# Performance work log

Measured on AMD Instinct MI355X. Metric: run time of the kernel, lower is better.

## Reference

```python
import jax, jax.numpy as jnp
from jax import lax
import numpy as np

D_MODEL = 2048
BATCH = 2
SEQ = 4096
DEPTH = 1
DEC_BATCH = 8
DEC_SEQ = 1
PAST_LEN = 16384
PAGE_SIZE = 128

HEAD_DIM = 128
N_MIX_HEADS = D_MODEL // HEAD_DIM
SB_HEADS = N_MIX_HEADS // 2
GDN_HEADS = N_MIX_HEADS - SB_HEADS
SB_WIDTH = SB_HEADS * HEAD_DIM
GDN_WIDTH = GDN_HEADS * HEAD_DIM
MIX_WIDTH = SB_WIDTH + GDN_WIDTH
SB_BLOCK = 128
SB_SCALE = HEAD_DIM ** -0.5
SB_LOGIT_BIAS_INIT = -8.0
GDN_CONV = 4
GDN_CONV_CH = 3 * GDN_WIDTH
GDN_CHUNK = 64
D_FF = ((8 * D_MODEL // 3 + 127) // 128) * 128
FFN_CONV = 3
PLE_DIM = 256
EPS = 1e-6

O_SB_Q = 0
O_SB_K = O_SB_Q + SB_WIDTH
O_SB_V = O_SB_K + SB_WIDTH
O_GDN_QKV = O_SB_V + SB_WIDTH
O_GDN_Z = O_GDN_QKV + GDN_CONV_CH
O_GDN_A = O_GDN_Z + GDN_WIDTH
O_GDN_B = O_GDN_A + GDN_HEADS
IN_COLS = O_GDN_B + GDN_HEADS


def rms_norm(x, w):
    x32 = x.astype(jnp.float32)
    y = x32 * lax.rsqrt(jnp.mean(x32 * x32, axis=-1, keepdims=True) + EPS)
    return (y * w.astype(jnp.float32)).astype(x.dtype)


def l2_normalize(x):
    return x * lax.rsqrt(jnp.sum(x * x, axis=-1, keepdims=True) + 1e-6)


def causal_dwconv(xh, w):
    width = w.shape[0]
    t = xh.shape[1] - (width - 1)
    y = xh[:, 0:t] * w[0]
    for j in range(1, width):
        y = y + xh[:, j:j + t] * w[j]
    return y.astype(xh.dtype)


def sb_block(q_blk, k, v, logit_bias, q_start):
    tq, tk = q_blk.shape[1], k.shape[1]
    z = (jnp.einsum('bqhd,bkhd->bhqk', q_blk, k).astype(jnp.float32) * SB_SCALE
         + logit_bias.astype(jnp.float32)[None, :, None, None])
    qpos = q_start + jnp.arange(tq)
    kpos = jnp.arange(tk)
    valid = kpos[None, :] < qpos[:, None]
    log_beta = jax.nn.log_sigmoid(z)
    log_1m_beta = jnp.where(valid, log_beta - z, 0.0)
    between = lax.cumsum(log_1m_beta, axis=3, reverse=True) - log_1m_beta
    a = jnp.where(valid, jnp.exp(log_beta + between), 0.0)
    return jnp.einsum('bhqk,bkhd->bqhd', a.astype(v.dtype), v)


def sb_attention(q, k, v, logit_bias, q_offset):
    tq, tk = q.shape[1], k.shape[1]
    outs = []
    for start in range(0, tq, SB_BLOCK):
        stop = min(start + SB_BLOCK, tq)
        kend = min(tk, q_offset + stop)
        outs.append(sb_block(q[:, start:stop], k[:, :kend], v[:, :kend], logit_bias,
                             q_offset + start))
    return jnp.concatenate(outs, axis=1)


def to_chunks(x):
    b, tp, h = x.shape[:3]
    x = x.reshape((b, tp // GDN_CHUNK, GDN_CHUNK, h) + x.shape[3:])
    return jnp.moveaxis(x, (1, 3), (0, 2))


def gdn_chunked(q, k, v, g, beta, s0):
    b, t, h, dv = v.shape
    pad = (-t) % GDN_CHUNK
    if pad:
        padt = lambda a: jnp.pad(a, [(0, 0), (0, pad)] + [(0, 0)] * (a.ndim - 2))
        q, k, v, g, beta = padt(q), padt(k), padt(v), padt(g), padt(beta)
    q, k, v, g, beta = to_chunks(q), to_chunks(k), to_chunks(v), to_chunks(g), to_chunks(beta)
    gc = jnp.cumsum(g, axis=-1)
    kb = k * beta[..., None]
    vb = v * beta[..., None]
    idx = jnp.arange(GDN_CHUNK)
    tri = idx[:, None] >= idx[None, :]
    strict = idx[:, None] > idx[None, :]
    diff = gc[..., :, None] - gc[..., None, :]
    decay = jnp.where(tri, jnp.exp(jnp.where(tri, diff, 0.0)), 0.0)
    low = jnp.where(strict, jnp.einsum('nbhcd,nbhsd->nbhcs', kb, k) * decay, 0.0)
    unit_low = low + jnp.eye(GDN_CHUNK, dtype=low.dtype)
    rhs = jnp.concatenate([vb, kb * jnp.exp(gc)[..., None]], axis=-1)
    sol = lax.linalg.triangular_solve(unit_low, rhs, left_side=True, lower=True,
                                      unit_diagonal=True)
    u, w = sol[..., :dv], sol[..., dv:]
    qk = jnp.einsum('nbhcd,nbhsd->nbhcs', q, k) * decay

    def step(s, inp):
        q_i, k_i, u_i, w_i, qk_i, gc_i = inp
        v_new = u_i - jnp.einsum('bhcd,bhde->bhce', w_i, s)
        o_i = (jnp.einsum('bhcd,bhde->bhce', q_i * jnp.exp(gc_i)[..., None], s)
               + jnp.einsum('bhcs,bhse->bhce', qk_i, v_new))
        g_last = gc_i[..., -1:]
        s = (s * jnp.exp(g_last)[..., None]
             + jnp.einsum('bhcd,bhce->bhde', k_i * jnp.exp(g_last - gc_i)[..., None], v_new))
        return s, o_i

    s_final, o = lax.scan(step, s0, (q, k, u, w, qk, gc))
    o = jnp.moveaxis(o, (0, 2), (1, 3)).reshape(b, -1, h, dv)[:, :t]
    return o, s_final


def layer_forward(x, p, k_past, v_past, gdn_conv_hist, gdn_s0, ffn_conv_hist, q_offset,
                  attn_norm, w_in, sb_logit_bias, sb_out_norm, gdn_conv_w, gdn_a_log,
                  gdn_dt_bias, gdn_out_norm, w_out, ffn_norm, w_ffn_gate, w_ffn_up,
                  ffn_conv_w, w_ffn_down, ple_norm, w_ple_gate, w_ple_proj):
    b, t, _ = x.shape
    f32 = jnp.float32
    a = rms_norm(x, attn_norm)
    proj = a @ w_in

    sb_q = proj[..., O_SB_Q:O_SB_Q + SB_WIDTH].reshape(b, t, SB_HEADS, HEAD_DIM)
    sb_k = proj[..., O_SB_K:O_SB_K + SB_WIDTH].reshape(b, t, SB_HEADS, HEAD_DIM)
    sb_v = proj[..., O_SB_V:O_SB_V + SB_WIDTH].reshape(b, t, SB_HEADS, HEAD_DIM)
    if k_past is None:
        k_all, v_all = sb_k, sb_v
    else:
        k_all = jnp.concatenate([k_past.astype(sb_k.dtype), sb_k], axis=1)
        v_all = jnp.concatenate([v_past.astype(sb_v.dtype), sb_v], axis=1)
    o_sb = rms_norm(sb_attention(sb_q, k_all, v_all, sb_logit_bias, q_offset), sb_out_norm)

    conv_in = proj[..., O_GDN_QKV:O_GDN_QKV + GDN_CONV_CH]
    hist = jnp.concatenate([gdn_conv_hist.astype(conv_in.dtype), conv_in], axis=1)
    new_gdn_conv = hist[:, hist.shape[1] - (GDN_CONV - 1):]
    c = jax.nn.silu(causal_dwconv(hist, gdn_conv_w).astype(f32))
    gq = c[..., 0:GDN_WIDTH].reshape(b, t, GDN_HEADS, HEAD_DIM)
    gk = c[..., GDN_WIDTH:2 * GDN_WIDTH].reshape(b, t, GDN_HEADS, HEAD_DIM)
    gv = c[..., 2 * GDN_WIDTH:3 * GDN_WIDTH].reshape(b, t, GDN_HEADS, HEAD_DIM)
    gq = l2_normalize(gq) * (HEAD_DIM ** -0.5)
    gk = l2_normalize(gk)
    a_in = proj[..., O_GDN_A:O_GDN_A + GDN_HEADS].astype(f32)
    g = -jnp.exp(gdn_a_log.astype(f32)) * jax.nn.softplus(a_in + gdn_dt_bias.astype(f32))
    beta = jax.nn.sigmoid(proj[..., O_GDN_B:O_GDN_B + GDN_HEADS].astype(f32))
    o_gdn, s_new = gdn_chunked(gq, gk, gv, g, beta, gdn_s0.astype(f32))
    z = proj[..., O_GDN_Z:O_GDN_Z + GDN_WIDTH].reshape(b, t, GDN_HEADS, HEAD_DIM).astype(f32)
    o_gdn = rms_norm(o_gdn, gdn_out_norm) * jax.nn.silu(z)

    mix = jnp.concatenate([o_sb.reshape(b, t, SB_WIDTH).astype(x.dtype),
                           o_gdn.reshape(b, t, GDN_WIDTH).astype(x.dtype)], axis=-1)
    h = x + mix @ w_out

    f = rms_norm(h, ffn_norm)
    gate_pre = f @ w_ffn_gate
    ghist = jnp.concatenate([ffn_conv_hist.astype(gate_pre.dtype), gate_pre], axis=1)
    new_ffn_conv = ghist[:, ghist.shape[1] - (FFN_CONV - 1):]
    gate = causal_dwconv(ghist, ffn_conv_w)
    h = h + (jax.nn.silu(gate) * (f @ w_ffn_up)) @ w_ffn_down

    ple_gate = jax.nn.sigmoid(rms_norm(h, ple_norm) @ w_ple_gate)
    h = h + (p @ w_ple_proj) * ple_gate
    return h, sb_k, sb_v, new_gdn_conv, s_new.astype(gdn_s0.dtype), new_ffn_conv


def setup_inputs(seed: int = 0) -> dict:
    key = jax.random.key(seed)
    ks = jax.random.split(key, 32)
    f32 = jnp.float32
    n_pages = PAST_LEN // PAGE_SIZE
    n_pool = (DEC_BATCH * n_pages * 5) // 4

    def nrm(k, shape, scale=1.0):
        return jax.random.normal(k, shape, f32) * scale

    def gain(k, shape):
        return 1.0 + 0.01 * jax.random.normal(k, shape, f32)

    page_table = jax.random.permutation(ks[0], n_pool)[:DEC_BATCH * n_pages]
    page_table = page_table.reshape(DEC_BATCH, n_pages).astype(jnp.int32)
    dt = jnp.exp(jax.random.uniform(ks[1], (DEPTH, GDN_HEADS), f32,
                                    float(np.log(1e-3)), float(np.log(1e-1))))
    gdn_dt_bias = dt + jnp.log(-jnp.expm1(-dt))
    gdn_a_log = jnp.log(jax.random.uniform(ks[2], (DEPTH, GDN_HEADS), f32, 1.0, 16.0))
    return {
        'x_prompt': nrm(ks[3], (BATCH, SEQ, D_MODEL)),
        'x_sample': nrm(ks[4], (DEC_BATCH, DEC_SEQ, D_MODEL)),
        'cache_sb_k': nrm(ks[5], (DEPTH, n_pool, PAGE_SIZE, SB_HEADS, HEAD_DIM)),
        'cache_sb_v': nrm(ks[6], (DEPTH, n_pool, PAGE_SIZE, SB_HEADS, HEAD_DIM)),
        'page_table': page_table,
        'state_gdn_conv': nrm(ks[7], (DEPTH, DEC_BATCH, GDN_CONV - 1, GDN_CONV_CH)),
        'state_gdn_rec': nrm(ks[8], (DEPTH, DEC_BATCH, GDN_HEADS, HEAD_DIM, HEAD_DIM), 0.1),
        'state_ffn_conv': nrm(ks[9], (DEPTH, DEC_BATCH, FFN_CONV - 1, D_FF)),
        'p_prompt': nrm(ks[10], (DEPTH, BATCH, SEQ, PLE_DIM)),
        'p_sample': nrm(ks[11], (DEPTH, DEC_BATCH, DEC_SEQ, PLE_DIM)),
        'attn_norm': gain(ks[12], (DEPTH, D_MODEL)),
        'w_in': nrm(ks[13], (DEPTH, D_MODEL, IN_COLS), D_MODEL ** -0.5),
        'sb_logit_bias': SB_LOGIT_BIAS_INIT + 0.1 * jax.random.normal(ks[27], (DEPTH, SB_HEADS), f32),
        'sb_out_norm': gain(ks[14], (DEPTH, HEAD_DIM)),
        'gdn_conv_w': nrm(ks[15], (DEPTH, GDN_CONV, GDN_CONV_CH), GDN_CONV ** -0.5),
        'gdn_a_log': gdn_a_log,
        'gdn_dt_bias': gdn_dt_bias,
        'gdn_out_norm': gain(ks[16], (DEPTH, HEAD_DIM)),
        'w_out': nrm(ks[17], (DEPTH, MIX_WIDTH, D_MODEL), MIX_WIDTH ** -0.5),
        'ffn_norm': gain(ks[18], (DEPTH, D_MODEL)),
        'w_ffn_gate': nrm(ks[19], (DEPTH, D_MODEL, D_FF), D_MODEL ** -0.5),
        'w_ffn_up': nrm(ks[20], (DEPTH, D_MODEL, D_FF), D_MODEL ** -0.5),
        'ffn_conv_w': nrm(ks[21], (DEPTH, FFN_CONV, D_FF), FFN_CONV ** -0.5),
        'w_ffn_down': nrm(ks[22], (DEPTH, D_FF, D_MODEL), D_FF ** -0.5),
        'ple_norm': gain(ks[23], (DEPTH, D_MODEL)),
        'w_ple_gate': nrm(ks[24], (DEPTH, D_MODEL, D_MODEL), D_MODEL ** -0.5),
        'w_ple_proj': nrm(ks[25], (DEPTH, PLE_DIM, D_MODEL), PLE_DIM ** -0.5),
        'final_norm': gain(ks[26], (D_MODEL,)),
    }


def reference(x_prompt, x_sample, cache_sb_k, cache_sb_v, page_table, state_gdn_conv,
              state_gdn_rec, state_ffn_conv, p_prompt, p_sample, attn_norm, w_in,
              sb_logit_bias, sb_out_norm, gdn_conv_w, gdn_a_log, gdn_dt_bias, gdn_out_norm,
              w_out, ffn_norm, w_ffn_gate, w_ffn_up, ffn_conv_w, w_ffn_down, ple_norm,
              w_ple_gate, w_ple_proj, final_norm):
    bp = x_prompt.shape[0]
    bs = x_sample.shape[0]
    past_len = page_table.shape[1] * cache_sb_k.shape[2]
# ... rest of the reference not shown
```

## Files before the change

kernel.hip:

```cpp
#include <hip/hip_runtime.h>
#include <cstdio>
#include <cstdint>

#ifndef MK_N_LAUNCHES
#define MK_N_LAUNCHES 1
#endif

namespace pg8 {
#define PG8_LAS __attribute__((address_space(3)))
typedef unsigned short bf16_t;
typedef short bf16x8 __attribute__((ext_vector_type(8)));
typedef float f32x4 __attribute__((ext_vector_type(4)));
typedef unsigned u32x4 __attribute__((ext_vector_type(4)));
constexpr int BM = 256, BK = 64, HALF = 128, HTB = HALF * BK * 2  , STAGE_BYTES = 8 * HTB, NXCD = 8, WGM = 8;

__host__ __device__ __forceinline__ int lds_byte(int r, int c) { const int st = (r >> 4) * 2 + (c >> 5), rr = r & 15, cc = c & 31, ob = rr * 64 + cc * 2; return st * 1024 + (ob ^ (((ob >> 9) & 1) << 5)); }
__host__ __device__ __forceinline__ void stage_rc(int b, int& R, int& C) { const int st = b / 1024, sb = b % 1024, swz = sb ^ (((sb >> 9) & 1) << 5); R = (st >> 1) * 16 + swz / 64; C = (st & 1) * 32 + (swz % 64) / 2; }
__host__ __device__ __forceinline__ int perm32(int rho) { const int n = rho >> 4, i = rho & 15; return 8 * (i >> 2) + 4 * n + (i & 3); }

struct Unit { int pm, pn; };
struct Gemm { const bf16_t* A; const bf16_t* Bt; int M, N, K; };

struct StaticOrder {
    int nM, nN, nwg, G, c;
// ... 349 lines not shown
constexpr size_t WS_PB = WS_XN + (size_t)M * D * 2;
constexpr size_t WS_Q = WS_PB + (size_t)M * PLE * 2;
constexpr size_t WS_K = WS_Q + (size_t)M * SBW * 2;
constexpr size_t WS_V = WS_K + (size_t)M * SBW * 2;
constexpr size_t WS_CIN = WS_V + (size_t)M * SBW * 2;
constexpr size_t WS_Z = WS_CIN + (size_t)M * CONVCH * 2;
constexpr size_t WS_G = WS_Z + (size_t)M * GW * 2;
constexpr size_t WS_BETA = WS_G + (size_t)M * NH * 4;
constexpr size_t WS_GQ = WS_BETA + (size_t)M * NH * 4;
constexpr size_t WS_GK = WS_GQ + (size_t)M * GW * 4;
constexpr size_t WS_GV = WS_GK + (size_t)M * GW * 4;
constexpr size_t WS_GO = WS_GV + (size_t)M * GW * 4;
constexpr size_t WS_GSF = WS_GO;
constexpr size_t WS_MIX = WS_GO + (size_t)M * GW * 4;
constexpr size_t WS_H1 = WS_MIX + (size_t)M * D * 2;
constexpr size_t WS_H1B = WS_H1 + (size_t)M * D * 4;
constexpr size_t WS_ACT = WS_H1B + (size_t)M * D * 2;
constexpr size_t WS_TAIL = WS_ACT + (size_t)M * DFF * 2;
constexpr size_t WS_FIXG = WS_TAIL + (size_t)32 * 2 * DFF * 4;
constexpr size_t WS_FIXU = WS_FIXG + (size_t)32 * 2 * DFF * 4;
constexpr size_t WS_H2 = WS_FIXU + (size_t)32 * 2 * DFF * 4;
constexpr size_t WS_H2B = WS_H2 + (size_t)M * D * 4;
constexpr size_t WS_PP = WS_H2B + (size_t)M * D * 2;
constexpr size_t WS_S = WS_PP + (size_t)M * D * 4;
constexpr size_t S_A = 0;
constexpr size_t S_PROJ = S_A + MS * D;
constexpr size_t S_GQ = S_PROJ + MS * IN_COLS;
constexpr size_t S_GK = S_GQ + MS * GW;
constexpr size_t S_GV = S_GK + MS * GW;
constexpr size_t S_G = S_GV + MS * GW;
constexpr size_t S_BETA = S_G + 64;
constexpr size_t S_GO = S_BETA + 64;
constexpr size_t S_PART = S_GO + MS * GW;
constexpr int DSEG = 32, DPART = 132;
constexpr size_t S_MIX = S_PART + (size_t)MS * NH * DSEG * DPART;
constexpr size_t S_H1 = S_MIX + MS * D;
constexpr size_t S_GP = S_H1 + MS * D;
constexpr size_t S_UP = S_GP + MS * DFF;
constexpr size_t S_ACT = S_UP + MS * DFF;
constexpr size_t S_H2 = S_ACT + MS * DFF;
constexpr size_t S_PG = S_H2 + MS * D;
constexpr size_t S_PP = S_PG + MS * D;
constexpr size_t S_END = S_PP + MS * D;
constexpr size_t WS_GREC = ((WS_S + S_END * 4 + 4095) / 4096) * 4096;
constexpr size_t WS_GEG = WS_GREC + (size_t)16 * 64 * 73728;
constexpr size_t WS_DUMMY = WS_GEG + 16 * 64 * 4;
constexpr size_t WS_END = WS_DUMMY + (size_t)M * 4;

constexpr int RING_OFF = 0, RING_BYTES = 131072;
constexpr int HALO_OFF = RING_BYTES;
constexpr int LDSCTL_OFF = 151552, MISC_OFF = LDSCTL_OFF + 320;
constexpr int LDS_BYTES = 155648;
constexpr int NWAVES = 8;

#define GAS __attribute__((address_space(1)))
#define LAS __attribute__((address_space(3)))
typedef unsigned short bf16;
typedef unsigned v4u __attribute__((ext_vector_type(4)));
typedef unsigned v2u __attribute__((ext_vector_type(2)));
typedef float f32x4 __attribute__((ext_vector_type(4)));
typedef float f32x2 __attribute__((ext_vector_type(2)));
typedef GAS unsigned gu32;
typedef short bf16x8 __attribute__((ext_vector_type(8)));
typedef short s16x4 __attribute__((ext_vector_type(4)));
typedef float f32x16 __attribute__((ext_vector_type(16)));
typedef __bf16 bf16x2_t __attribute__((ext_vector_type(2)));
__device__ __forceinline__ unsigned cvt2bf(float lo, float hi) { const f32x2 v = {lo, hi}; return __builtin_bit_cast(unsigned, __builtin_convertvector(v, bf16x2_t)); }
// ... 299 lines not shown
__device__ __forceinline__ void sb_query_simple(Frame& F, int b, int h, int t, LAS float* qs) {
    const bf16* Qb = WSP(bf16, WS_Q); const bf16* Kb = WSP(bf16, WS_K); const bf16* Vb = WSP(bf16, WS_V); bf16* MIX = WSP(bf16, WS_MIX);
    const size_t row = (size_t)b * T + t; const int lane = F.lane;
    { const unsigned w = *(const unsigned*)(Qb + row * SBW + h * HD + 2 * lane); qs[2 * lane] = bf_lo(w); qs[2 * lane + 1] = bf_hi(w); }
    LDS_WAIT(); asm volatile("" ::: "memory");
    const float ch = kin(12)[h];
    float o0 = 0.f, o1 = 0.f, R = 0.f;
    const int nblk = (t + 63) >> 6;
    for (int blk = nblk - 1; blk >= 0; --blk) {
        const int k0 = blk * 64, key = k0 + lane; const bool valid = key < t;
        const v4u* kr = (const v4u*)(Kb + ((size_t)b * T + key) * SBW + h * HD);
        float dot = 0.f;
#pragma unroll
        for (int c = 0; c < 16; ++c) { const v4u w = kr[c]; const f32x4 qa = *(const LAS f32x4*)(qs + 8 * c), qb = *(const LAS f32x4*)(qs + 8 * c + 4);
            dot += bf_lo(w.x) * qa.x + bf_hi(w.x) * qa.y + bf_lo(w.y) * qa.z + bf_hi(w.y) * qa.w + bf_lo(w.z) * qb.x + bf_hi(w.z) * qb.y + bf_lo(w.w) * qb.z + bf_hi(w.w) * qb.w; }
        const float z = dot * SB_SCALE + ch;
        const float sp = softplus_f(z);
        const float L = valid ? -sp : 0.f, lb = z - sp;
        float s = L;
#pragma unroll
        for (int o = 1; o < 64; o <<= 1) { const float tmp = __shfl_down(s, o); if (lane + o < 64) s += tmp; }
        const float tot = __shfl(s, 0);
        const float a = valid ? __expf(lb + (s - L) + R) : 0.f;
        R += tot;
        const bf16* vr = Vb + ((size_t)b * T + k0) * SBW + h * HD + 2 * lane;
#pragma unroll 8
        for (int j = 0; j < 64; ++j) { const float aj = __shfl(a, j); const unsigned w = *(const unsigned*)(vr + (size_t)j * SBW); o0 += aj * bf_lo(w); o1 += aj * bf_hi(w); }
    }
    const float ss = wave_sum(o0 * o0 + o1 * o1); const float rs = rsqrtf(ss * (1.f / HD) + EPS);
    const float* nw = kin(13);
    *(unsigned*)(MIX + row * D + h * HD + 2 * lane) = pk2(o0 * rs * nw[2 * lane], o1 * rs * nw[2 * lane + 1]);
}

__device__ __forceinline__ void sb_decode_segment(Frame& F, int b, int h, int seg) {
    const float* q = SSP(S_PROJ) + (size_t)b * IN_COLS + h * HD;
    const float* CK = kin(2); const float* CV = kin(3); const int* PT = (const int*)kin(4);
    const int lane = F.lane, half = lane >> 5, l32 = lane & 31;
    const f32x4 q4 = *(const f32x4*)(q + 4 * l32);
    const float ch = kin(12)[h];
    f32x4 o4 = {0.f, 0.f, 0.f, 0.f}; float R = 0.f;
    for (int blk = 7; blk >= 0; --blk) {
        const int p0 = seg * 512 + blk * 64;
        const int page = PT[b * NPAGES + (p0 >> 7)];
        const size_t base = (((size_t)page * PAGE + (p0 & 127)) * NH + h) * HD;
        float z = 0.f;
#pragma unroll 16
        for (int i = 0; i < 32; ++i) {
            const f32x4 k4 = *(const f32x4*)(CK + base + (size_t)(2 * i + half) * (NH * HD) + 4 * l32);
            float p = (k4.x * q4.x + k4.y * q4.y) + (k4.z * q4.z + k4.w * q4.w);
            p += __shfl_xor(p, 1); p += __shfl_xor(p, 2); p += __shfl_xor(p, 4); p += __shfl_xor(p, 8); p += __shfl_xor(p, 16);
            const float pe = __shfl(p, 0), po = __shfl(p, 32);
            if (lane == 2 * i) z = pe; if (lane == 2 * i + 1) z = po;
        }
        z = z * SB_SCALE + ch;
        const float sp = softplus_f(z);
        const float L = -sp, lb = z - sp;
        float s = L;
#pragma unroll
        for (int o = 1; o < 64; o <<= 1) { const float tmp = __shfl_down(s, o); if (lane + o < 64) s += tmp; }
        const float tot = __shfl(s, 0);
        const float a = __expf(lb + (s - L) + R);
        R += tot;
#pragma unroll 16
        for (int i = 0; i < 32; ++i) { const float aj = __shfl(a, 2 * i + half); const f32x4 v = *(const f32x4*)(CV + base + (size_t)(2 * i + half) * (NH * HD) + 4 * l32); o4 += aj * v; }
    }
    o4.x += __shfl_xor(o4.x, 32); o4.y += __shfl_xor(o4.y, 32); o4.z += __shfl_xor(o4.z, 32); o4.w += __shfl_xor(o4.w, 32);
    float* P = SSP(S_PART) + ((size_t)(b * NH + h) * DSEG + seg) * DPART;
    if (half == 0) *(f32x4*)(P + 4 * l32) = o4; if (lane == 0) P[128] = R;
}

__device__ __forceinline__ unsigned offb(unsigned row, unsigned ch) { return 256u * row + 16u * (ch ^ (((row & 3u) << 2) | ((row >> 2) & 3u))); }
constexpr float LOG2E = 1.4426950408889634f;

__device__ __forceinline__ void sb_attn_unit(Frame& F, int b, int h, int qb) {
    const bf16* Qb = WSP(bf16, WS_Q); const bf16* Kb = WSP(bf16, WS_K); const bf16* Vb = WSP(bf16, WS_V); bf16* MIX = WSP(bf16, WS_MIX);
    const int lane = F.lane, r32 = lane & 31, hh = lane >> 5;
    const int q0w = 256 * qb + 32 * F.wave;
    LAS unsigned char* KB0 = F.lds + RING_OFF; LAS unsigned char* VB0 = F.lds + RING_OFF + 32768;
    bf16x8 qf[8];
    { const bf16* qp = Qb + ((size_t)b * T + q0w + r32) * SBW + h * HD + 8 * hh;
#pragma unroll
      for (int s = 0; s < 8; ++s) qf[s] = *(const bf16x8*)(qp + 16 * s); }
    const float k1 = SB_SCALE * LOG2E, k2 = kin(12)[h] * LOG2E;
    f32x16 oacc[4];
#pragma unroll
    for (int d = 0; d < 4; ++d)
#pragma unroll
        for (int i = 0; i < 16; ++i) oacc[d][i] = 0.f;
    float R = 1.f;
    const int nt = 4 * qb + 4;
    const int srow = F.tid >> 4, sch = F.tid & 15;
    const size_t gbase = ((size_t)b * T) * SBW + h * HD + sch * 8;
    v4u rk[2], rv[2];
#define SB_LOAD(k0_) do { _Pragma("unroll") for (int i_ = 0; i_ < 2; ++i_) { const size_t o_ = gbase + (size_t)((k0_) + srow + 32 * i_) * SBW; rk[i_] = *(const v4u*)(Kb + o_); rv[i_] = *(const v4u*)(Vb + o_); } } while (0)
    const unsigned kwo = (unsigned)((sch >> 1) * 1024 + srow * 32 + (((sch & 1) ^ ((srow >> 3) & 1)) * 16));
    const unsigned vwo = (unsigned)((((srow >> 3) * 4 + (sch >> 2)) * 512) + (srow & 7) * 64 + (sch & 3) * 16);
#define SB_WRITE(buf_) do { _Pragma("unroll") for (int i_ = 0; i_ < 2; ++i_) { *(LAS v4u*)(KB0 + (buf_) * 16384 + kwo + i_ * 8192) = rk[i_]; *(LAS v4u*)(VB0 + (buf_) * 16384 + vwo + i_ * 8192) = rv[i_]; } } while (0)
    SB_LOAD(64 * (nt - 1)); SB_WRITE(0);
    __syncthreads();
    const int tq = (lane & 15) >> 2, tp = lane & 3, tblk = (lane >> 4) & 1;
    const unsigned kro = (unsigned)(r32 * 32 + ((hh ^ ((r32 >> 3) & 1)) * 16));
// ... 44 lines not shown
                        const bf16x8 vf = __builtin_shufflevector(lo, hi, 0, 1, 2, 3, 4, 5, 6, 7);
                        oacc[db] = __builtin_amdgcn_mfma_f32_32x32x16_bf16(vf, pf, oacc[db], 0, 0, 0);
                    }
                }
        }
        if (it + 1 < nt) SB_WRITE(buf ^ 1);
        __syncthreads();
    }
#undef SB_LOAD
#undef SB_WRITE
    float ss = 0.f;
#pragma unroll
    for (int d = 0; d < 4; ++d)
#pragma unroll
        for (int i = 0; i < 16; ++i) ss += oacc[d][i] * oacc[d][i];
    ss += __shfl_xor(ss, 32);
    const float rs = rsqrtf(ss * (1.f / HD) + EPS);
    const float* nw = kin(13);
    bf16* op = MIX + ((size_t)b * T + q0w + r32) * D + h * HD + 4 * hh;
#pragma unroll
    for (int d = 0; d < 4; ++d)
#pragma unroll
        for (int g = 0; g < 4; ++g) { const int dd = 32 * d + 8 * g + 4 * hh; const f32x4 w4 = *(const f32x4*)(nw + dd);
            v2u w; w.x = cvt2bf(oacc[d][4 * g] * rs * w4.x, oacc[d][4 * g + 1] * rs * w4.y); w.y = cvt2bf(oacc[d][4 * g + 2] * rs * w4.z, oacc[d][4 * g + 3] * rs * w4.w);
            *(v2u*)(op + 32 * d + 8 * g) = w; }
}

constexpr int GREC_WF = 0, GREC_KTF = 16384, GREC_UF = 32768, GREC_SCAN = 49152  , GREC_QF = 49152, GREC_QKF = 65536, GREC_BYTES = 73728;
constexpr int NCHUNK = T / 64;
constexpr int PL_LOW = 0  , PL_TK = 16384, PL_TQ = 32768, PL_TKBG = 49152, PL_TKT = 65536, PL_TVB = 81920, PL_TT = 98304  , PL_GC = 107520  , PL_BETA = 107776, PL_CW = 108032  ;
__device__ __forceinline__ unsigned rowimg(unsigned row, unsigned c16) { return ((row >> 5) * 8 + (c16 >> 1)) * 1024 + (row & 31) * 32 + (((c16 & 1) ^ ((row >> 3) & 1)) * 16); }
__device__ __forceinline__ unsigned trimg(unsigned row, unsigned c16) { return ((row >> 3) * 4 + (c16 >> 2)) * 512 + (row & 7) * 64 + (c16 & 3) * 16; }

__device__ __forceinline__ void gdn_prep_unit(Frame& F, int chain, int ci, unsigned char* rec, float* EGp) {
    int lane = F.lane, tid = F.tid; asm volatile("" : "+v"(lane), "+v"(tid));
    const int b = chain >> 3, h = chain & 7, r32 = lane & 31, hh = lane >> 5;
    const size_t R0 = (size_t)b * T + 64 * ci;
    unsigned lb0 = 0; asm volatile("" : "+v"(lb0));
    LAS unsigned char* L = F.lds + lb0;
    LAS float* GC = (LAS float*)(L + PL_GC); LAS float* BE = (LAS float*)(L + PL_BETA); LAS float* LOW = (LAS float*)(L + PL_LOW);
    const bf16* CIN = WSP(bf16, WS_CIN); const float* cw = kin(14);
    for (int i = tid - 64; i >= 0 && i < 4 * 3 * 128; i += 448) { const int j = i / 384, seg = (i / 128) % 3, c = i & 127; ((LAS float*)(L + PL_CW))[i] = cw[j * CONVCH + seg * GW + h * HD + c]; }
    if (F.wave == 0) { float g = WSP(float, WS_G)[(R0 + lane) * NH + h];
#pragma unroll
        for (int o = 1; o < 64; o <<= 1) { const float t = __shfl_up(g, o); if (lane >= o) g += t; }
        GC[lane] = g; BE[lane] = WSP(float, WS_BETA)[(R0 + lane) * NH + h]; }
    __syncthreads();
    {
        const int t = tid >> 3, sub = tid & 7; const int tseq = 64 * ci + t;
        const float gc = GC[t], gl = GC[63], be = BE[t];
        const float egc = __expf(gc), egl = __expf(gl - gc);
        float val[3][16];
        v4u cin[4][3][2]; float tmask[4];
#pragma unroll
        for (int j = 0; j < 4; ++j) { const bool ok = (tseq - 3 + j) >= 0; tmask[j] = ok ? 1.f : 0.f; const size_t rr = ok ? (R0 + t - 3 + j) : R0;
#pragma unroll
            for (int seg = 0; seg < 3; ++seg) { const bf16* p = CIN + rr * CONVCH + seg * GW + h * HD + 16 * sub; cin[j][seg][0] = *(const v4u*)p; cin[j][seg][1] = *(const v4u*)(p + 8); } }
#pragma unroll
        for (int seg = 0; seg < 3; ++seg) {
            float a[16];
#pragma unroll
            for (int e = 0; e < 16; ++e) a[e] = 0.f;
#pragma unroll
            for (int j = 0; j < 4; ++j) {
                const v4u w0 = cin[j][seg][0], w1 = cin[j][seg][1];
                const unsigned ww[8] = {w0.x, w0.y, w0.z, w0.w, w1.x, w1.y, w1.z, w1.w};
                const LAS f32x4* wl = (const LAS f32x4*)(L + PL_CW + ((j * 3 + seg) * 128 + 16 * sub) * 4);
                const f32x4 c0 = wl[0] * tmask[j], c1 = wl[1] * tmask[j], c2 = wl[2] * tmask[j], c3 = wl[3] * tmask[j];
                const float cwv[16] = {c0.x, c0.y, c0.z, c0.w, c1.x, c1.y, c1.z, c1.w, c2.x, c2.y, c2.z, c2.w, c3.x, c3.y, c3.z, c3.w};
#pragma unroll
                for (int e = 0; e < 8; ++e) { a[2 * e] += bf_lo(ww[e]) * cwv[2 * e]; a[2 * e + 1] += bf_hi(ww[e]) * cwv[2 * e + 1]; }
            }
            float ss = 0.f;
#pragma unroll
            for (int e = 0; e < 16; ++e) { a[e] = silu_f(a[e]); ss += a[e] * a[e]; }
// ... 24 lines not shown
    {
        const int which = F.wave >> 2, ta = (F.wave >> 1) & 1, tb = F.wave & 1;
        const unsigned aro = r32 * 32 + ((hh ^ ((r32 >> 3) & 1)) * 16);
        f32x16 acc;
#pragma unroll
        for (int i = 0; i < 16; ++i) acc[i] = 0.f;
        const bool zero_tile = (which == 0) ? (ta < tb) : (ta > tb);
        if (!zero_tile) {
#pragma unroll
            for (int ks = 0; ks < 8; ++ks) {
                const bf16x8 af = *(const LAS bf16x8*)(L + PL_TK + aro + (ta * 8 + ks) * 1024);
                const bf16x8 bfr = *(const LAS bf16x8*)(L + (which == 0 ? PL_TK : PL_TQ) + aro + (tb * 8 + ks) * 1024);
                acc = __builtin_amdgcn_mfma_f32_32x32x16_bf16(af, bfr, acc, 0, 0, 0);
            }
        }
        if (which == 0) {
            const int s = 32 * tb + r32; const float gs = GC[s];
#pragma unroll
            for (int g = 0; g < 4; ++g) { const int c0 = 32 * ta + 8 * g + 4 * hh; const f32x4 gc4 = *(const LAS f32x4*)(GC + c0), be4 = *(const LAS f32x4*)(BE + c0);
#pragma unroll
                for (int j = 0; j < 4; ++j) { const float e = __expf(fminf(gc4[j] - gs, 0.f)); const float v = be4[j] * acc[4 * g + j] * e; LOW[(c0 + j) * 64 + s] = (c0 + j > s) ? v : 0.f; } }
        } else {
            const int c = 32 * tb + r32; const float gcc = GC[c]; float v[16];
#pragma unroll
            for (int g = 0; g < 4; ++g) { const int s0 = 32 * ta + 8 * g + 4 * hh; const f32x4 gc4 = *(const LAS f32x4*)(GC + s0);
#pragma unroll
                for (int j = 0; j < 4; ++j) { const float e = __expf(fminf(gcc - gc4[j], 0.f)); const float x = acc[4 * g + j] * e; v[4 * g + j] = (c >= s0 + j) ? x : 0.f; } }
#pragma unroll
            for (int s = 0; s < 2; ++s) { v4u f; f.x = cvt2bf(v[8 * s], v[8 * s + 1]); f.y = cvt2bf(v[8 * s + 2], v[8 * s + 3]); f.z = cvt2bf(v[8 * s + 4], v[8 * s + 5]); f.w = cvt2bf(v[8 * s + 6], v[8 * s + 7]);
                *(v4u*)(rec + GREC_QKF + (tb * 4 + 2 * ta + s) * 1024 + lane * 16) = f; }
        }
    }
    __syncthreads();
    if (F.wave == 0) {
        float Tc[64];
#pragma unroll
        for (int c = 0; c < 64; ++c) {
            float a0 = 0.f, a1 = 0.f, a2 = 0.f, a3 = 0.f;
#pragma unroll
            for (int s4 = 0; s4 < (c + 3) / 4; ++s4) { const f32x4 l4 = *(const LAS f32x4*)(LOW + c * 64 + 4 * s4);
                a0 += l4.x * Tc[4 * s4]; if (4 * s4 + 1 < c) a1 += l4.y * Tc[4 * s4 + 1]; if (4 * s4 + 2 < c) a2 += l4.z * Tc[4 * s4 + 2]; if (4 * s4 + 3 < c) a3 += l4.w * Tc[4 * s4 + 3]; }
            Tc[c] = ((c == lane) ? 1.f : 0.f) - ((a0 + a1) + (a2 + a3));
        }
#pragma unroll
        for (int c = 0; c < 64; ++c) *(LAS bf16*)(L + PL_TT + c * 144 + lane * 2) = (bf16)f2bf(Tc[c]);
    }
    __syncthreads();
    {
        const int tq = (lane & 15) >> 2, tp = lane & 3, tblk = (lane >> 4) & 1;
        const unsigned trn = hh * 2048 + tq * 64 + tblk * 32 + tp * 8;
        const unsigned trm = (4 * hh + tq) * 64 + tblk * 32 + tp * 8;
        const unsigned tro = r32 * 144 + hh * 16;
        {
            const int ct = F.wave >> 2, et = F.wave & 3; f32x16 acc;
#pragma unroll
            for (int i = 0; i < 16; ++i) acc[i] = 0.f;
#pragma unroll
            for (int ks = 0; ks < 4; ++ks) {
                const bf16x8 af = *(const LAS bf16x8*)(L + PL_TT + tro + ct * 32 * 144 + ks * 32);
                const s16x4 lo = __builtin_amdgcn_ds_read_tr16_b64_v4i16((LAS s16x4*)(L + PL_TVB + trn + ks * 4096 + et * 512));
                const s16x4 hi = __builtin_amdgcn_ds_read_tr16_b64_v4i16((LAS s16x4*)(L + PL_TVB + trn + ks * 4096 + et * 512 + 256));
                acc = __builtin_amdgcn_mfma_f32_32x32x16_bf16(af, __builtin_shufflevector(lo, hi, 0, 1, 2, 3, 4, 5, 6, 7), acc, 0, 0, 0);
            }
            v4u f0, f1; f0.x = cvt2bf(acc[0], acc[1]); f0.y = cvt2bf(acc[2], acc[3]); f0.z = cvt2bf(acc[4], acc[5]); f0.w = cvt2bf(acc[6], acc[7]);
            f1.x = cvt2bf(acc[8], acc[9]); f1.y = cvt2bf(acc[10], acc[11]); f1.z = cvt2bf(acc[12], acc[13]); f1.w = cvt2bf(acc[14], acc[15]);
            unsigned char* up = rec + GREC_UF + (et * 2 + ct) * 2048 + lane * 32; *(v4u*)up = f0; *(v4u*)(up + 16) = f1;
        }
        {
            const int dt = F.wave >> 1, ct = F.wave & 1; f32x16 acc;
#pragma unroll
            for (int i = 0; i < 16; ++i) acc[i] = 0.f;
#pragma unroll
            for (int ks = 0; ks < 4; ++ks) {
                const s16x4 lo = __builtin_amdgcn_ds_read_tr16_b64_v4i16((LAS s16x4*)(L + PL_TKBG + trn + ks * 4096 + dt * 512));
                const s16x4 hi = __builtin_amdgcn_ds_read_tr16_b64_v4i16((LAS s16x4*)(L + PL_TKBG + trn + ks * 4096 + dt * 512 + 256));
                const bf16x8 bfr = *(const LAS bf16x8*)(L + PL_TT + tro + ct * 32 * 144 + ks * 32);
                acc = __builtin_amdgcn_mfma_f32_32x32x16_bf16(__builtin_shufflevector(lo, hi, 0, 1, 2, 3, 4, 5, 6, 7), bfr, acc, 0, 0, 0);
            }
// ... 122 lines not shown
        unsigned ow[8];
#pragma unroll
        for (int e = 0; e < 8; ++e) ow[e] = cvt2bf(x[2 * e] * rs * gn[2 * e] * silu_f(bf_lo(zw[e])), x[2 * e + 1] * rs * gn[2 * e + 1] * silu_f(bf_hi(zw[e])));
        bf16* mp = WSP(bf16, WS_MIX) + row * D + SBW + h * HD + 16 * sub;
        *(v4u*)mp = (v4u){ow[0], ow[1], ow[2], ow[3]}; *(v4u*)(mp + 8) = (v4u){ow[4], ow[5], ow[6], ow[7]};
    }
    __syncthreads();
}

#ifndef REP_PHASE
#define REP_PHASE -1
#endif
#ifndef REP_N
#define REP_N 0
#endif
#ifndef REP_SCAN
#define REP_SCAN 0
#endif
#ifndef REP_ATTN
#define REP_ATTN 0
#endif

__device__ __forceinline__ void p2_mixers(Frame& F, unsigned* qctr) {
    _Pragma("unroll") for (int rs_ = 0; rs_ < 1 + REP_SCAN; ++rs_) if (F.bid < NB * NH) gdn_scan_chain(F, F.bid);
    __syncthreads();
    _Pragma("unroll") for (int ra_ = 0; ra_ < 1 + REP_ATTN; ++ra_)
    for (int u = F.bid; u < NB * NH * 16; u += F.G) { const int bh = u & 15, qb = u >> 4; sb_attn_unit(F, bh >> 3, bh & 7, qb); }
    const int gw = F.bid * NWAVES + F.wave, NGW = F.G * NWAVES;
    for (int it = gw; it < MS * NH * 32; it += NGW) {
        const int chain = it >> 5, slice = it & 31, b = chain >> 3, h = chain & 7;
        gdn_recur_wave<false>(SSP(S_GQ), SSP(S_GK), SSP(S_GV), SSP(S_G), SSP(S_BETA), GW, NH, (size_t)b, 1, h, slice,
                              kin(6) + (size_t)chain * HD * HD, F.out + OUT_GRECS + (size_t)chain * HD * HD, SSP(S_GO), F.lane);
    }
    for (;;) {
        const unsigned v = __hip_atomic_fetch_add(qctr, 1u, __ATOMIC_RELAXED, __HIP_MEMORY_SCOPE_AGENT);
        const int it = (int)(__builtin_amdgcn_readfirstlane(v) >> 6);
        if (it >= MS * NH * DSEG) break;
        const int bh = it / DSEG, seg = it % DSEG; sb_decode_segment(F, bh >> 3, bh & 7, seg);
    }
}

__device__ __forceinline__ void p2_finish(Frame& F) {
    const int gw = F.bid * NWAVES + F.wave, NGW = F.G * NWAVES;
    const float* gnw = kin(17);
    for (int u = F.bid; u < NB * NH * NCHUNK; u += F.G) gdn_out_unit(F, u & 15, u >> 4);
    if (F.bid == F.G - 1) {
        for (int bh = F.wave; bh < MS * NH; bh += NWAVES) {
            const int b = bh >> 3, h = bh & 7;
            { const f32x2 o = *(const f32x2*)(SSP(S_GO) + (size_t)b * GW + h * HD + 2 * F.lane);
              const float rs = rsqrtf(wave_sum(o.x * o.x + o.y * o.y) * (1.f / HD) + EPS);
              const float* z = SSP(S_PROJ) + (size_t)b * IN_COLS + O_GZ + h * HD + 2 * F.lane;
              float* mo = SSP(S_MIX) + (size_t)b * D + SBW + h * HD + 2 * F.lane;
              mo[0] = o.x * rs * gnw[2 * F.lane] * silu_f(z[0]); mo[1] = o.y * rs * gnw[2 * F.lane + 1] * silu_f(z[1]); }
            { float o0 = 0.f, o1 = 0.f, R = 0.f;
              for (int seg = DSEG - 1; seg >= 0; --seg) { const float* P = SSP(S_PART) + ((size_t)bh * DSEG + seg) * DPART; const float e = __expf(R); o0 += e * P[2 * F.lane]; o1 += e * P[2 * F.lane + 1]; R += P[128]; }
              const float rs = rsqrtf(wave_sum(o0 * o0 + o1 * o1) * (1.f / HD) + EPS); const float* nw = kin(13);
              float* mo = SSP(S_MIX) + (size_t)b * D + h * HD + 2 * F.lane; mo[0] = o0 * rs * nw[2 * F.lane]; mo[1] = o1 * rs * nw[2 * F.lane + 1]; }
        }
    }
}

__device__ __forceinline__ void p4b_fixup(Frame& F) {
    const float* TAIL = WSP(float, WS_TAIL); const float* FIXG = WSP(float, WS_FIXG); const float* FIXU = WSP(float, WS_FIXU); bf16* ACT = WSP(bf16, WS_ACT); const float* cw = kin(22);
    const int total = 32 * 2 * DFF;
    for (int i = F.bid * 512 + F.tid; i < total; i += F.G * 512) {
        const int pm = i / (2 * DFF), rr = (i / DFF) & 1, c = i % DFF;
        if ((pm & 15) == 0) continue;
        const float t0 = TAIL[((size_t)(pm - 1) * 2 + 0) * DFF + c], t1 = TAIL[((size_t)(pm - 1) * 2 + 1) * DFF + c];
        float g = FIXG[((size_t)pm * 2 + rr) * DFF + c];
        g += (rr == 0) ? (cw[c] * t0 + cw[DFF + c] * t1) : (cw[c] * t1);
        ACT[(size_t)(pm * 256 + rr) * DFF + c] = (bf16)f2bf(silu_f(g) * FIXU[((size_t)pm * 2 + rr) * DFF + c]);
    }
    const float* st = kin(7); const float* GP = SSP(S_GP); const float* UP = SSP(S_UP); float* SACT = SSP(S_ACT);
    for (int i = F.bid * 512 + F.tid; i < MS * DFF; i += F.G * 512) {
        const int b = i / DFF, c = i % DFF;
        const float s0 = st[((size_t)b * 2 + 0) * DFF + c], s1 = st[((size_t)b * 2 + 1) * DFF + c], gp = GP[i];
        const float g = cw[c] * s0 + cw[DFF + c] * s1 + cw[2 * DFF + c] * gp;
        SACT[i] = silu_f(g) * UP[i];
        F.out[OUT_FCONVS + ((size_t)b * 2 + 0) * DFF + c] = s1; F.out[OUT_FCONVS + ((size_t)b * 2 + 1) * DFF + c] = gp;
    }
}

__device__ __forceinline__ void p7_final(Frame& F) {
    const int gw = F.bid * NWAVES + F.wave, NGW = F.G * NWAVES;
    const float* fw = kin(27); const float* ss3 = (const float*)(F.ctl + CW_SUMSQ3);
    for (int m = gw; m < M; m += NGW) {
        const float rs = rsqrtf(ss3[m] * (1.f / D) + EPS);
        f32x4* y = (f32x4*)(F.out + OUT_Y + (size_t)m * D) + F.lane; const f32x4* w = (const f32x4*)fw + F.lane;
#pragma unroll
        for (int j = 0; j < 8; ++j) y[64 * j] = y[64 * j] * rs * w[64 * j];
    }
// ... 15 lines not shown
__global__ void __launch_bounds__(NWAVES * 64, 2) hymba_fwd(Args args) {
    extern __shared__ __attribute__((aligned(16))) unsigned char lds[];
    Frame F;
    F.lds = (LAS unsigned char*)lds;
    F.MISC = (volatile LAS unsigned*)(F.lds + MISC_OFF);
    F.tid = threadIdx.x; F.lane = F.tid & 63; F.wave = __builtin_amdgcn_readfirstlane(F.tid >> 6);
    F.G = gridDim.x; F.bid = blockIdx.x;
    F.ws = args.ws; F.ctl = (unsigned*)(args.ws + WS_CTL); F.out = args.out;
    for (int u = F.tid; u < (LDS_BYTES - LDSCTL_OFF) / 4; u += NWAVES * 64) ((LAS unsigned*)(F.lds + LDSCTL_OFF))[u] = 0u;
    __syncthreads();
    XcdBarrier bar; bar.bar = F.ctl + CW_BAR; bar.x = 0; bar.st = nullptr;
    if (N_LAUNCHES == 1) bar = xcd_barrier_post(F.ctl + CW_BAR, F.MISC + 8);
#define GRID_BAR() do { if (N_LAUNCHES == 1) xcd_barrier(bar); } while (0)
    const int lo = args.ph_lo, hi = args.ph_hi;
#define IN(k) (lo <= (k) && (k) < hi)
#define NREP(k) ((k) == REP_PHASE ? 1 + REP_N : 1)
    float* ss1 = (float*)(F.ctl + CW_SUMSQ1); float* ss2 = (float*)(F.ctl + CW_SUMSQ2); float* ss3 = (float*)(F.ctl + CW_SUMSQ3); float* dummy = WSP(float, WS_DUMMY);

    if (IN(0)) { _Pragma("unroll") for (int rep = 0; rep < NREP(0); ++rep) p0_prologue(F); GRID_BAR(); }
    if (IN(1)) { _Pragma("unroll") for (int rep = 0; rep < NREP(1); ++rep) {
        { pg8::Gemm g{WSP(bf16, WS_XN), WSP(bf16, WS_WIN), M, NPROJ_PAD, D}; pg8::StaticOrder S; S.init(M, NPROJ_PAD, F.G, F.bid);
          pg8::EpiProj E{WSP(bf16, WS_Q), WSP(bf16, WS_K), WSP(bf16, WS_V), WSP(bf16, WS_CIN), WSP(bf16, WS_Z), F.out + OUT_K, F.out + OUT_V, F.out + OUT_GCONV, WSP(float, WS_G), WSP(float, WS_BETA), kin(15), kin(16)};
          pg8::gemm_phase<pg8::EpiProj, pg8::StaticOrder, true, true>(F.lds + RING_OFF, g, S, E); }
        { pg8::Gemm g{WSP(bf16, WS_PB), WSP(bf16, WS_WPP), M, D, PLE}; pg8::StaticOrder S; S.init(M, D, F.G, F.bid);
          pg8::EpiBf16 E{WSP(bf16, WS_PP), D};
          pg8::gemm_phase<pg8::EpiBf16, pg8::StaticOrder, true, true>(F.lds + RING_OFF, g, S, E); }
        { SEpiStore E{SSP(S_PROJ), IN_COLS, IN_COLS}; sample_gemm(F, SSP(S_A), D, false, WSP(bf16, WS_WIN), 225, E); }
        if (rep == 0) { constexpr int T0 = (29 * 32) % 256; convert_set(F, 1, (F.bid - T0) * NWAVES + F.wave, (F.G - T0) * NWAVES); }
        }
        GRID_BAR();
    }
    if (IN(2)) { _Pragma("unroll") for (int rep = 0; rep < NREP(2); ++rep) {
        for (int u = F.bid; u < NB * NH * NCHUNK; u += F.G) { const int chain = u & 15, ci = u >> 4;
            gdn_prep_unit(F, chain, ci, F.ws + WS_GREC + ((size_t)chain * NCHUNK + ci) * GREC_BYTES, WSP(float, WS_GEG) + chain * NCHUNK + ci); }
        gdn_prep_sample(F); }
        GRID_BAR(); }
    if (IN(3)) { _Pragma("unroll") for (int rep = 0; rep < NREP(3); ++rep) p2_mixers(F, F.ctl + CW_QUEUE + 64 * rep); GRID_BAR(); }
    if (IN(4)) { _Pragma("unroll") for (int rep = 0; rep < NREP(4); ++rep) p2_finish(F); GRID_BAR(); }
    if (IN(5)) { _Pragma("unroll") for (int rep = 0; rep < NREP(5); ++rep) {
        { pg8::Gemm g{WSP(bf16, WS_MIX), WSP(bf16, WS_WOUT), M, D, D}; pg8::StaticOrder S; S.init(M, D, F.G, F.bid);
          pg8::EpiResid<false> E{kin(0), WSP(bf16, WS_H1B), rep == 0 ? ss1 : dummy, D};
          pg8::gemm_phase<pg8::EpiResid<false>, pg8::StaticOrder, true, true>(F.lds + RING_OFF, g, S, E); }
        { SEpiAdd E{kin(1), SSP(S_H1), D}; sample_gemm(F, SSP(S_MIX), D, false, WSP(bf16, WS_WOUT), D / 32, E); }
        }
        GRID_BAR();
    }
    if (IN(6)) { _Pragma("unroll") for (int rep = 0; rep < NREP(6); ++rep) {
        { pg8::Gemm g{WSP(bf16, WS_H1B), WSP(bf16, WS_WGU), M, NGU, D}; pg8::StaticOrder S; S.init(M, NGU, F.G, F.bid);
          pg8::EpiGateUp E{ss1, kin(22), WSP(bf16, WS_ACT), WSP(float, WS_TAIL), WSP(float, WS_FIXG), WSP(float, WS_FIXU), F.out + OUT_FCONV, (PG8_LAS float*)(F.lds + HALO_OFF)};
          pg8::gemm_phase<pg8::EpiGateUp, pg8::StaticOrder, true, true>(F.lds + RING_OFF, g, S, E); }
        { SEpiGateUp E{SSP(S_GP), SSP(S_UP)}; sample_gemm(F, SSP(S_H1), D, true, WSP(bf16, WS_WGU), NGU / 32, E); }
        if (rep == 0) { constexpr int T1 = (43 * 32) % 256; convert_set(F, 2, (F.bid - T1) * NWAVES + F.wave, (F.G - T1) * NWAVES); }
        }
        GRID_BAR();
    }
    if (IN(7)) { _Pragma("unroll") for (int rep = 0; rep < NREP(7); ++rep) p4b_fixup(F); GRID_BAR(); }
    if (IN(8)) { _Pragma("unroll") for (int rep = 0; rep < NREP(8); ++rep) {
        { pg8::Gemm g{WSP(bf16, WS_ACT), WSP(bf16, WS_WDN), M, D, DFF}; pg8::StaticOrder S; S.init(M, D, F.G, F.bid);
          pg8::EpiResid<true> E{WSP(bf16, WS_H1B), WSP(bf16, WS_H2B), rep == 0 ? ss2 : dummy, D};
          pg8::gemm_phase<pg8::EpiResid<true>, pg8::StaticOrder, true, true>(F.lds + RING_OFF, g, S, E); }
        { SEpiAdd E{SSP(S_H1), SSP(S_H2), D}; sample_gemm(F, SSP(S_ACT), DFF, false, WSP(bf16, WS_WDN), D / 32, E); }
        }
        GRID_BAR();
    }
    if (IN(9)) { _Pragma("unroll") for (int rep = 0; rep < NREP(9); ++rep) {
        { pg8::Gemm g{WSP(bf16, WS_H2B), WSP(bf16, WS_WPG), M, D, D}; pg8::StaticOrder S; S.init(M, D, F.G, F.bid);
          pg8::EpiPle E{WSP(bf16, WS_H2B), WSP(bf16, WS_PP), ss2, F.out + OUT_Y, rep == 0 ? ss3 : dummy, D};
          pg8::gemm_phase<pg8::EpiPle, pg8::StaticOrder, true, true>(F.lds + RING_OFF, g, S, E); }
        { SEpiStore E{SSP(S_PG), D, D}; sample_gemm(F, SSP(S_H2), D, true, WSP(bf16, WS_WPG), D / 32, E); }
        { SEpiStore E{SSP(S_PP), D, D}; sample_gemm(F, kin(9), PLE, false, WSP(bf16, WS_WPP), D / 32, E); }
// ... 28 lines not shown
```

Before: 1.594 ms.

## Split paged decode attention into 64-key blocks and overlap with GDN prep

Paged stick-breaking decode attention is split from 32 segments of 512 keys into 256 independent 64-key blocks. The per-block log-space prefix sum becomes a multiplicative prefix product using exp2/rcp sigmoid, with all K/V rows loaded up front. Idle waves in the GDN prep phase now pull decode blocks from the shared atomic queue while wave 0 builds the T matrix, and the final combine is spread across blocks and batch-loaded. This moves decode work off the critical path and raises parallelism, at the cost of a larger partials buffer and a longer combine. The multiplicative product may lose precision relative to the log-space sum.

Result: no change. 1.573 ms (-1.3%).

```diff
diff --git a/kernel.hip b/kernel.hip
--- a/kernel.hip
+++ b/kernel.hip
@@ -405,7 +405,7 @@
 constexpr size_t S_BETA = S_G + 64;
 constexpr size_t S_GO = S_BETA + 64;
 constexpr size_t S_PART = S_GO + MS * GW;
-constexpr int DSEG = 32, DPART = 132;
+constexpr int DSEG = 256, DPART = 132;
 constexpr size_t S_MIX = S_PART + (size_t)MS * NH * DSEG * DPART;
 constexpr size_t S_H1 = S_MIX + MS * D;
 constexpr size_t S_GP = S_H1 + MS * D;
@@ -771,41 +771,61 @@
     *(unsigned*)(MIX + row * D + h * HD + 2 * lane) = pk2(o0 * rs * nw[2 * lane], o1 * rs * nw[2 * lane + 1]);
 }
 
-__device__ __forceinline__ void sb_decode_segment(Frame& F, int b, int h, int seg) {
+__device__ __forceinline__ void sb_decode_block(Frame& F, int bh, int blk) {
+    const int b = bh >> 3, h = bh & 7;
     const float* q = SSP(S_PROJ) + (size_t)b * IN_COLS + h * HD;
     const float* CK = kin(2); const float* CV = kin(3); const int* PT = (const int*)kin(4);
-    const int lane = F.lane, half = lane >> 5, l32 = lane & 31;
+    int lane = F.lane; asm volatile("" : "+v"(lane));
+    const int half = lane >> 5, l32 = lane & 31;
     const f32x4 q4 = *(const f32x4*)(q + 4 * l32);
-    const float ch = kin(12)[h];
-    f32x4 o4 = {0.f, 0.f, 0.f, 0.f}; float R = 0.f;
-    for (int blk = 7; blk >= 0; --blk) {
-        const int p0 = seg * 512 + blk * 64;
-        const int page = PT[b * NPAGES + (p0 >> 7)];
-        const size_t base = (((size_t)page * PAGE + (p0 & 127)) * NH + h) * HD;
-        float z = 0.f;
-#pragma unroll 16
-        for (int i = 0; i < 32; ++i) {
-            const f32x4 k4 = *(const f32x4*)(CK + base + (size_t)(2 * i + half) * (NH * HD) + 4 * l32);
-            float p = (k4.x * q4.x + k4.y * q4.y) + (k4.z * q4.z + k4.w * q4.w);
+    const float k2 = kin(12)[h] * 1.4426950408889634f, k1 = SB_SCALE * 1.4426950408889634f;
+    const int p0 = blk * 64;
+    const int page = PT[b * NPAGES + (p0 >> 7)];
+    const size_t base = (((size_t)page * PAGE + (p0 & 127)) * NH + h) * HD;
+    int zi = 0;
+#pragma unroll
+    for (int hb = 0; hb < 2; ++hb) {
+        f32x4 kv[16];
+#pragma unroll
+        for (int i = 0; i < 16; ++i) kv[i] = *(const f32x4*)(CK + base + (size_t)(32 * hb + 2 * i + half) * (NH * HD) + 4 * l32);
+#pragma unroll
+        for (int i = 0; i < 16; ++i) {
+            float p = (kv[i].x * q4.x + kv[i].y * q4.y) + (kv[i].z * q4.z + kv[i].w * q4.w);
             p += __shfl_xor(p, 1); p += __shfl_xor(p, 2); p += __shfl_xor(p, 4); p += __shfl_xor(p, 8); p += __shfl_xor(p, 16);
-            const float pe = __shfl(p, 0), po = __shfl(p, 32);
-            if (lane == 2 * i) z = pe; if (lane == 2 * i + 1) z = po;
-        }
-        z = z * SB_SCALE + ch;
-        const float sp = softplus_f(z);
-        const float L = -sp, lb = z - sp;
-        float s = L;
-#pragma unroll
-        for (int o = 1; o < 64; o <<= 1) { const float tmp = __shfl_down(s, o); if (lane + o < 64) s += tmp; }
-        const float tot = __shfl(s, 0);
-        const float a = __expf(lb + (s - L) + R);
-        R += tot;
-#pragma unroll 16
-        for (int i = 0; i < 32; ++i) { const float aj = __shfl(a, 2 * i + half); const f32x4 v = *(const f32x4*)(CV + base + (size_t)(2 * i + half) * (NH * HD) + 4 * l32); o4 += aj * v; }
+            const int pe = __builtin_amdgcn_readlane(__builtin_bit_cast(int, p), 0), po = __builtin_amdgcn_readlane(__builtin_bit_cast(int, p), 32);
+            asm volatile("s_nop 3\n\tv_writelane_b32 %0, %1, %2" : "+v"(zi) : "s"(pe), "i"(32 * hb + 2 * i)); asm volatile("v_writelane_b32 %0, %1, %2" : "+v"(zi) : "s"(po), "i"(32 * hb + 2 * i + 1));
+        }
+    }
+    const float z = __builtin_bit_cast(float, zi);
+    const float e = __builtin_amdgcn_exp2f(-(z * k1 + k2));
+    const float be = __builtin_amdgcn_rcpf(1.0f + e), m = 1.0f - be;
+    float s = m;
+#pragma unroll
+    for (int o = 1; o < 64; o <<= 1) { const float t = __shfl_down(s, o); if (lane + o < 64) s *= t; }
+    const float tot = __shfl(s, 0);
+    const float sx = __shfl_down(s, 1);
+    const float a = be * (lane < 63 ? sx : 1.0f);
+    f32x4 o4 = {0.f, 0.f, 0.f, 0.f};
+#pragma unroll
+    for (int hb = 0; hb < 2; ++hb) {
+        f32x4 vv[16];
+#pragma unroll
+        for (int i = 0; i < 16; ++i) vv[i] = *(const f32x4*)(CV + base + (size_t)(32 * hb + 2 * i + half) * (NH * HD) + 4 * l32);
+#pragma unroll
+        for (int i = 0; i < 16; ++i) { const float aj = __shfl(a, 32 * hb + 2 * i + half); o4 += aj * vv[i]; }
     }
     o4.x += __shfl_xor(o4.x, 32); o4.y += __shfl_xor(o4.y, 32); o4.z += __shfl_xor(o4.z, 32); o4.w += __shfl_xor(o4.w, 32);
-    float* P = SSP(S_PART) + ((size_t)(b * NH + h) * DSEG + seg) * DPART;
-    if (half == 0) *(f32x4*)(P + 4 * l32) = o4; if (lane == 0) P[128] = R;
+    float* P = SSP(S_PART) + ((size_t)bh * DSEG + blk) * DPART;
+    if (half == 0) *(f32x4*)(P + 4 * l32) = o4; if (lane == 0) P[128] = tot;
+}
+__device__ __forceinline__ void sb_decode_pull(Frame& F, unsigned* qctr, volatile LAS unsigned* stop) {
+    for (;;) {
+        if (stop && __builtin_amdgcn_readfirstlane(*stop) != 0u) break;
+        const unsigned v = __hip_atomic_fetch_add(qctr, 1u, __ATOMIC_RELAXED, __HIP_MEMORY_SCOPE_AGENT);
+        const int it = (int)(__builtin_amdgcn_readfirstlane(v) >> 6);
+        if (it >= MS * NH * DSEG) break;
+        sb_decode_block(F, it >> 8, it & 255);
+    }
 }
 
 __device__ __forceinline__ unsigned offb(unsigned row, unsigned ch) { return 256u * row + 16u * (ch ^ (((row & 3u) << 2) | ((row >> 2) & 3u))); }
@@ -916,7 +936,7 @@
 __device__ __forceinline__ unsigned rowimg(unsigned row, unsigned c16) { return ((row >> 5) * 8 + (c16 >> 1)) * 1024 + (row & 31) * 32 + (((c16 & 1) ^ ((row >> 3) & 1)) * 16); }
 __device__ __forceinline__ unsigned trimg(unsigned row, unsigned c16) { return ((row >> 3) * 4 + (c16 >> 2)) * 512 + (row & 7) * 64 + (c16 & 3) * 16; }
 
-__device__ __forceinline__ void gdn_prep_unit(Frame& F, int chain, int ci, unsigned char* rec, float* EGp) {
+__device__ __forceinline__ void gdn_prep_unit(Frame& F, int chain, int ci, unsigned char* rec, float* EGp, unsigned* qctr) {
     int lane = F.lane, tid = F.tid; asm volatile("" : "+v"(lane), "+v"(tid));
     const int b = chain >> 3, h = chain & 7, r32 = lane & 31, hh = lane >> 5;
     const size_t R0 = (size_t)b * T + 64 * ci;
@@ -925,6 +945,7 @@
     LAS float* GC = (LAS float*)(L + PL_GC); LAS float* BE = (LAS float*)(L + PL_BETA); LAS float* LOW = (LAS float*)(L + PL_LOW);
     const bf16* CIN = WSP(bf16, WS_CIN); const float* cw = kin(14);
     for (int i = tid - 64; i >= 0 && i < 4 * 3 * 128; i += 448) { const int j = i / 384, seg = (i / 128) % 3, c = i & 127; ((LAS float*)(L + PL_CW))[i] = cw[j * CONVCH + seg * GW + h * HD + c]; }
+    if (tid == 0) F.MISC[16] = 0u;
     if (F.wave == 0) { float g = WSP(float, WS_G)[(R0 + lane) * NH + h];
 #pragma unroll
         for (int o = 1; o < 64; o <<= 1) { const float t = __shfl_up(g, o); if (lane >= o) g += t; }
@@ -1015,6 +1036,7 @@
         }
     }
     __syncthreads();
+    if (F.wave != 0) sb_decode_pull(F, qctr, F.MISC + 16);
     if (F.wave == 0) {
         float Tc[64];
 #pragma unroll
@@ -1027,6 +1049,7 @@
         }
 #pragma unroll
         for (int c = 0; c < 64; ++c) *(LAS bf16*)(L + PL_TT + c * 144 + lane * 2) = (bf16)f2bf(Tc[c]);
+        F.MISC[16] = 1u;
     }
     __syncthreads();
     {
@@ -1215,31 +1238,30 @@
         gdn_recur_wave<false>(SSP(S_GQ), SSP(S_GK), SSP(S_GV), SSP(S_G), SSP(S_BETA), GW, NH, (size_t)b, 1, h, slice,
                               kin(6) + (size_t)chain * HD * HD, F.out + OUT_GRECS + (size_t)chain * HD * HD, SSP(S_GO), F.lane);
     }
-    for (;;) {
-        const unsigned v = __hip_atomic_fetch_add(qctr, 1u, __ATOMIC_RELAXED, __HIP_MEMORY_SCOPE_AGENT);
-        const int it = (int)(__builtin_amdgcn_readfirstlane(v) >> 6);
-        if (it >= MS * NH * DSEG) break;
-        const int bh = it / DSEG, seg = it % DSEG; sb_decode_segment(F, bh >> 3, bh & 7, seg);
-    }
+    sb_decode_pull(F, qctr, nullptr);
 }
 
 __device__ __forceinline__ void p2_finish(Frame& F) {
     const int gw = F.bid * NWAVES + F.wave, NGW = F.G * NWAVES;
     const float* gnw = kin(17);
     for (int u = F.bid; u < NB * NH * NCHUNK; u += F.G) gdn_out_unit(F, u & 15, u >> 4);
-    if (F.bid == F.G - 1) {
-        for (int bh = F.wave; bh < MS * NH; bh += NWAVES) {
-            const int b = bh >> 3, h = bh & 7;
-            { const f32x2 o = *(const f32x2*)(SSP(S_GO) + (size_t)b * GW + h * HD + 2 * F.lane);
-              const float rs = rsqrtf(wave_sum(o.x * o.x + o.y * o.y) * (1.f / HD) + EPS);
-              const float* z = SSP(S_PROJ) + (size_t)b * IN_COLS + O_GZ + h * HD + 2 * F.lane;
-              float* mo = SSP(S_MIX) + (size_t)b * D + SBW + h * HD + 2 * F.lane;
-              mo[0] = o.x * rs * gnw[2 * F.lane] * silu_f(z[0]); mo[1] = o.y * rs * gnw[2 * F.lane + 1] * silu_f(z[1]); }
-            { float o0 = 0.f, o1 = 0.f, R = 0.f;
-              for (int seg = DSEG - 1; seg >= 0; --seg) { const float* P = SSP(S_PART) + ((size_t)bh * DSEG + seg) * DPART; const float e = __expf(R); o0 += e * P[2 * F.lane]; o1 += e * P[2 * F.lane + 1]; R += P[128]; }
-              const float rs = rsqrtf(wave_sum(o0 * o0 + o1 * o1) * (1.f / HD) + EPS); const float* nw = kin(13);
-              float* mo = SSP(S_MIX) + (size_t)b * D + h * HD + 2 * F.lane; mo[0] = o0 * rs * nw[2 * F.lane]; mo[1] = o1 * rs * nw[2 * F.lane + 1]; }
-        }
+    if (F.wave == 0 && F.G - 1 - F.bid < MS * NH) {
+        const int bh = F.G - 1 - F.bid, b = bh >> 3, h = bh & 7;
+        { const f32x2 o = *(const f32x2*)(SSP(S_GO) + (size_t)b * GW + h * HD + 2 * F.lane);
+          const float rs = rsqrtf(wave_sum(o.x * o.x + o.y * o.y) * (1.f / HD) + EPS);
+          const float* z = SSP(S_PROJ) + (size_t)b * IN_COLS + O_GZ + h * HD + 2 * F.lane;
+          float* mo = SSP(S_MIX) + (size_t)b * D + SBW + h * HD + 2 * F.lane;
+          mo[0] = o.x * rs * gnw[2 * F.lane] * silu_f(z[0]); mo[1] = o.y * rs * gnw[2 * F.lane + 1] * silu_f(z[1]); }
+        { float o0 = 0.f, o1 = 0.f, R = 1.f;
+          const float* P = SSP(S_PART) + (size_t)bh * DSEG * DPART;
+          for (int s0 = DSEG - 32; s0 >= 0; s0 -= 32) {
+              float pa[32], pb[32], pr[32];
+#pragma unroll
+              for (int i = 0; i < 32; ++i) { const float* Pi = P + (size_t)(s0 + i) * DPART; const f32x2 v = *(const f32x2*)(Pi + 2 * F.lane); pa[i] = v.x; pb[i] = v.y; pr[i] = Pi[128]; }
+#pragma unroll
+              for (int i = 31; i >= 0; --i) { o0 += R * pa[i]; o1 += R * pb[i]; R *= pr[i]; } }
+          const float rs = rsqrtf(wave_sum(o0 * o0 + o1 * o1) * (1.f / HD) + EPS); const float* nw = kin(13);
+          float* mo = SSP(S_MIX) + (size_t)b * D + h * HD + 2 * F.lane; mo[0] = o0 * rs * nw[2 * F.lane]; mo[1] = o1 * rs * nw[2 * F.lane + 1]; }
     }
 }
 
@@ -1321,10 +1343,10 @@
     }
     if (IN(2)) { _Pragma("unroll") for (int rep = 0; rep < NREP(2); ++rep) {
         for (int u = F.bid; u < NB * NH * NCHUNK; u += F.G) { const int chain = u & 15, ci = u >> 4;
-            gdn_prep_unit(F, chain, ci, F.ws + WS_GREC + ((size_t)chain * NCHUNK + ci) * GREC_BYTES, WSP(float, WS_GEG) + chain * NCHUNK + ci); }
+            gdn_prep_unit(F, chain, ci, F.ws + WS_GREC + ((size_t)chain * NCHUNK + ci) * GREC_BYTES, WSP(float, WS_GEG) + chain * NCHUNK + ci, F.ctl + CW_QUEUE); }
         gdn_prep_sample(F); }
         GRID_BAR(); }
-    if (IN(3)) { _Pragma("unroll") for (int rep = 0; rep < NREP(3); ++rep) p2_mixers(F, F.ctl + CW_QUEUE + 64 * rep); GRID_BAR(); }
+    if (IN(3)) { _Pragma("unroll") for (int rep = 0; rep < NREP(3); ++rep) p2_mixers(F, F.ctl + CW_QUEUE); GRID_BAR(); }
     if (IN(4)) { _Pragma("unroll") for (int rep = 0; rep < NREP(4); ++rep) p2_finish(F); GRID_BAR(); }
     if (IN(5)) { _Pragma("unroll") for (int rep = 0; rep < NREP(5); ++rep) {
         { pg8::Gemm g{WSP(bf16, WS_MIX), WSP(bf16, WS_WOUT), M, D, D}; pg8::StaticOrder S; S.init(M, D, F.G, F.bid);
```
